# Kernel optimization log

Hardware: AMD Instinct MI355X
Metric: run time of the kernel (lower is better)

## Reference

```python
"""Hybrid bidirectional encoder trunk: 2 layers of macaron-SwiGLU + parallel head groups
(LongNet-style dilated sliding-window attention  ||  windowed GQA with per-head sink),
T5 relative-position bias shared by all layers, RMSNorm pre-norm, final RMSNorm.

Inputs:  x_prompt (BATCH, SEQ, D_MODEL), x_sample (DEC_BATCH, DEC_SEQ, D_MODEL), weights.
Outputs: (y_prompt (BATCH, SEQ, D_MODEL), y_sample (DEC_BATCH, DEC_SEQ, D_MODEL)).
"""
import jax, jax.numpy as jnp
from jax import lax
import numpy as np

D_MODEL = 1024
BATCH = 16
SEQ = 4096
DEPTH = 2
DEC_BATCH = 4
DEC_SEQ = 4096

HEAD_DIM = 64
N_HEADS_A = 8
N_HEADS_B = 8
N_KV_B = 2
MIX_WIDTH = (N_HEADS_A + N_HEADS_B) * HEAD_DIM
DILATED_PAIRS = ((128, 1), (512, 4), (2048, 16))
WINDOW_B = 128
D_FF = 2816
N_BUCKETS = 32
MAX_DISTANCE = 1024
EPS = 1e-6
NEG_INF = -1e30
IN_WIDTHS = (N_HEADS_A * HEAD_DIM, N_HEADS_A * HEAD_DIM, N_HEADS_A * HEAD_DIM,
             N_HEADS_B * HEAD_DIM, N_KV_B * HEAD_DIM, N_KV_B * HEAD_DIM)
W_IN_COLS = sum(IN_WIDTHS)


def rms_norm(x, g):
    x32 = x.astype(jnp.float32)
    y = x32 * lax.rsqrt(jnp.mean(x32 * x32, axis=-1, keepdims=True) + EPS)
    return (y * g.astype(jnp.float32)).astype(x.dtype)


def swiglu(x, w_gate, w_up, w_down):
    return (jax.nn.silu(x @ w_gate) * (x @ w_up)) @ w_down


def _rel_bucket(rel):
    nb = N_BUCKETS // 2
    max_exact = nb // 2
    n = np.abs(rel)
    large = max_exact + (np.log(np.maximum(n, 1).astype(np.float32) / max_exact)
                         / np.log(MAX_DISTANCE / max_exact) * (nb - max_exact)).astype(np.int32)
    large = np.minimum(large, nb - 1)
    return ((rel > 0).astype(np.int32) * nb + np.where(n < max_exact, n, large)).astype(np.int32)


def _band_bias(rel_table, head_lo, n_heads, win, dilation):
    qq = np.arange(win)[:, None]
    kk = np.arange(3 * win)[None, :]
    bucket = jnp.asarray(_rel_bucket((kk - win - qq) * dilation))
    b = rel_table[:, head_lo:head_lo + n_heads][bucket]
    return jnp.transpose(b, (2, 0, 1))


def band_attention(q, k, v, bias, win, sink=None):
    """Bidirectional banded attention |i-j| <= win, computed in blocks of win queries
    against the 3*win keys of the neighbouring blocks.
    q: (B, L, Hq, dh); k, v: (B, L, Hk, dh); bias: (Hq, win, 3win); sink: (Hq,) or None.
    Returns o (B, L, Hq, dh) and log-sum-exp (B, L, Hq) in float32."""
    B, L, Hq, dh = q.shape
    Hk = k.shape[2]
    G = Hq // Hk
    nblk = -(-L // win)
    Lp = nblk * win
    qp = jnp.pad(q, ((0, 0), (0, Lp - L), (0, 0), (0, 0))).reshape(B, nblk, win, Hk, G, dh)
    pad_kv = ((0, 0), (win, Lp - L + win), (0, 0), (0, 0))

    def blocks3(t):
        t = jnp.pad(t, pad_kv).reshape(B, nblk + 2, win, Hk, dh)
        return jnp.concatenate([t[:, :-2], t[:, 1:-1], t[:, 2:]], axis=2)

    kb, vb = blocks3(k), blocks3(v)
    s = jnp.einsum('bnqhgd,bnkhd->bnhgqk', qp, kb, preferred_element_type=jnp.float32) * (dh ** -0.5)
    s = s + bias.reshape(Hk, G, win, 3 * win).astype(jnp.float32)
    qq = np.arange(win)[:, None]
    kk = np.arange(3 * win)[None, :]
    band = np.abs(kk - win - qq) <= win
    kpos = np.arange(nblk)[:, None] * win + kk - win
    inside = (kpos >= 0) & (kpos < L)
    mask = jnp.asarray(band[None, :, :] & inside[:, None, :])
    s = jnp.where(mask[None, :, None, None], s, NEG_INF)
    m = jnp.max(s, axis=-1)
    if sink is not None:
        sink_l = sink.astype(jnp.float32).reshape(Hk, G, 1)
        m = jnp.maximum(m, sink_l)
    p = jnp.exp(s - m[..., None])
    denom = jnp.sum(p, axis=-1)
    if sink is not None:
        denom = denom + jnp.exp(sink_l - m)
    o = jnp.einsum('bnhgqk,bnkhd->bnqhgd', (p / denom[..., None]).astype(v.dtype), vb)
    o = o.reshape(B, Lp, Hq, dh)[:, :L]
    lse = jnp.transpose(m + jnp.log(denom), (0, 1, 4, 2, 3)).reshape(B, Lp, Hq)[:, :L]
    return o, lse


def dilated_attention(q, k, v, rel_table):
    """LongNet mixture of dilations, bidirectional: for each (window, dilation) pair every
    query attends to positions i + d*t, |d*t| <= window/2, keys gathered by stride
    (residue classes mod d); branch outputs combined with weights proportional to their
    softmax denominators. q, k, v: (B, S, H, dh)."""
    B, S, H, dh = q.shape
    outs, lses = [], []
    for window, d in DILATED_PAIRS:
        win = window // (2 * d)

        def to_sub(t):
            return jnp.transpose(t.reshape(B, S // d, d, H, dh), (0, 2, 1, 3, 4)).reshape(B * d, S // d, H, dh)

        bias = _band_bias(rel_table, 0, H, win, d)
        o, lse = band_attention(to_sub(q), to_sub(k), to_sub(v), bias, win)
        outs.append(jnp.transpose(o.reshape(B, d, S // d, H, dh), (0, 2, 1, 3, 4)).reshape(B, S, H, dh))
        lses.append(jnp.transpose(lse.reshape(B, d, S // d, H), (0, 2, 1, 3)).reshape(B, S, H))
    w = jax.nn.softmax(jnp.stack(lses, axis=0), axis=0)
    return jnp.einsum('ibsh,ibshd->bshd', w.astype(q.dtype), jnp.stack(outs, axis=0))


def encoder_layer(x, rel_table, ffn1_norm, ffn1_w_gate, ffn1_w_up, ffn1_w_down,
                  attn_norm, w_in, w_out, sink,
                  ffn2_norm, ffn2_w_gate, ffn2_w_up, ffn2_w_down):
    B, S, _ = x.shape
    x = x + 0.5 * swiglu(rms_norm(x, ffn1_norm), ffn1_w_gate, ffn1_w_up, ffn1_w_down)
    h = rms_norm(x, attn_norm)
    proj = h @ w_in
    offsets = np.cumsum(IN_WIDTHS)[:-1].tolist()
    qa, ka, va, qb, kb, vb = jnp.split(proj, offsets, axis=-1)
    qa = qa.reshape(B, S, N_HEADS_A, HEAD_DIM)
    ka = ka.reshape(B, S, N_HEADS_A, HEAD_DIM)
    va = va.reshape(B, S, N_HEADS_A, HEAD_DIM)
    qb = qb.reshape(B, S, N_HEADS_B, HEAD_DIM)
    kb = kb.reshape(B, S, N_KV_B, HEAD_DIM)
    vb = vb.reshape(B, S, N_KV_B, HEAD_DIM)
    oa = dilated_attention(qa, ka, va, rel_table)
    bias_b = _band_bias(rel_table, N_HEADS_A, N_HEADS_B, WINDOW_B, 1)
    ob, _ = band_attention(qb, kb, vb, bias_b, WINDOW_B, sink)
    o = jnp.concatenate([oa.reshape(B, S, -1), ob.reshape(B, S, -1)], axis=-1)
    x = x + o @ w_out
    x = x + 0.5 * swiglu(rms_norm(x, ffn2_norm), ffn2_w_gate, ffn2_w_up, ffn2_w_down)
    return x


def trunk(x, rel_table, ffn1_norm, ffn1_w_gate, ffn1_w_up, ffn1_w_down,
          attn_norm, w_in, w_out, sink,
          ffn2_norm, ffn2_w_gate, ffn2_w_up, ffn2_w_down, final_norm):
    for l in range(DEPTH):
        x = encoder_layer(x, rel_table, ffn1_norm[l], ffn1_w_gate[l], ffn1_w_up[l], ffn1_w_down[l],
                          attn_norm[l], w_in[l], w_out[l], sink[l],
                          ffn2_norm[l], ffn2_w_gate[l], ffn2_w_up[l], ffn2_w_down[l])
    return rms_norm(x, final_norm)


def setup_inputs(seed: int = 0) -> dict:
    key = jax.random.key(seed)
    ks = jax.random.split(key, 17)
    f32 = jnp.float32
    nrm = lambda k, shape, scale: jax.random.normal(k, shape, f32) * scale
    gain = lambda k, shape: 1.0 + 0.02 * jax.random.normal(k, shape, f32)
    return {
        'x_prompt': jax.random.normal(ks[0], (BATCH, SEQ, D_MODEL), f32),
        'x_sample': jax.random.normal(ks[1], (DEC_BATCH, DEC_SEQ, D_MODEL), f32),
        'rel_table': nrm(ks[2], (N_BUCKETS, N_HEADS_A + N_HEADS_B), 0.5),
        'ffn1_norm': gain(ks[3], (DEPTH, D_MODEL)),
        'ffn1_w_gate': nrm(ks[4], (DEPTH, D_MODEL, D_FF), D_MODEL ** -0.5),
        'ffn1_w_up': nrm(ks[5], (DEPTH, D_MODEL, D_FF), D_MODEL ** -0.5),
        'ffn1_w_down': nrm(ks[6], (DEPTH, D_FF, D_MODEL), D_FF ** -0.5),
        'attn_norm': gain(ks[7], (DEPTH, D_MODEL)),
        'w_in': nrm(ks[8], (DEPTH, D_MODEL, W_IN_COLS), D_MODEL ** -0.5),
        'w_out': nrm(ks[9], (DEPTH, MIX_WIDTH, D_MODEL), MIX_WIDTH ** -0.5),
        'sink': nrm(ks[10], (DEPTH, N_HEADS_B), 0.5),
        'ffn2_norm': gain(ks[11], (DEPTH, D_MODEL)),
        'ffn2_w_gate': nrm(ks[12], (DEPTH, D_MODEL, D_FF), D_MODEL ** -0.5),
        'ffn2_w_up': nrm(ks[13], (DEPTH, D_MODEL, D_FF), D_MODEL ** -0.5),
        'ffn2_w_down': nrm(ks[14], (DEPTH, D_FF, D_MODEL), D_FF ** -0.5),
        'final_norm': gain(ks[15], (D_MODEL,)),
    }


def reference(x_prompt, x_sample, rel_table, ffn1_norm, ffn1_w_gate, ffn1_w_up, ffn1_w_down,
              attn_norm, w_in, w_out, sink,
              ffn2_norm, ffn2_w_gate, ffn2_w_up, ffn2_w_down, final_norm):
    y_prompt = trunk(x_prompt, rel_table, ffn1_norm, ffn1_w_gate, ffn1_w_up, ffn1_w_down,
                     attn_norm, w_in, w_out, sink,
                     ffn2_norm, ffn2_w_gate, ffn2_w_up, ffn2_w_down, final_norm)
    y_sample = trunk(x_sample, rel_table, ffn1_norm, ffn1_w_gate, ffn1_w_up, ffn1_w_down,
                     attn_norm, w_in, w_out, sink,
                     ffn2_norm, ffn2_w_gate, ffn2_w_up, ffn2_w_down, final_norm)
    return (y_prompt, y_sample)
```

## Files before the change

kernel.hip:

```cpp
#include <hip/hip_runtime.h>
#include <hip/hip_cooperative_groups.h>
#include <cstdio>
#include <cstdint>
namespace cg = cooperative_groups;

#ifndef MK_PER_PHASE
#define MK_PER_PHASE 0
#endif

#define LAS __attribute__((address_space(3)))
typedef unsigned short bf16_t;
typedef short bf16x8 __attribute__((ext_vector_type(8)));
typedef float f32x4 __attribute__((ext_vector_type(4)));
typedef float f32x16 __attribute__((ext_vector_type(16)));
typedef unsigned u32x4 __attribute__((ext_vector_type(4)));
typedef unsigned u32x2 __attribute__((ext_vector_type(2)));
typedef short s16x4 __attribute__((ext_vector_type(4)));

constexpr int T = 81920, TP = 65536, DM = 1024, FF = 2816, NQKV = 2304, SEQ = 4096, NSEQ = 20;
constexpr float EPS = 1e-6f, LOG2E = 1.4426950408889634f;
constexpr float QSCALE = 0.125f * LOG2E;

constexpr size_t MiB = 1u << 20;
constexpr size_t WS_SS = 1 * MiB;
constexpr size_t WS_LSE = 4 * MiB;
constexpr size_t WS_W = 12 * MiB;
constexpr size_t W1_BYTES = (size_t)2 * FF * DM * 2, W2_BYTES = (size_t)DM * FF * 2, WIN_BYTES = (size_t)NQKV * DM * 2, WO_BYTES = (size_t)DM * DM * 2;
constexpr size_t WL_W1A = 0, WL_W2A = WL_W1A + W1_BYTES, WL_WIN = WL_W2A + W2_BYTES, WL_WO = WL_WIN + WIN_BYTES, WL_W1B = WL_WO + WO_BYTES, WL_W2B = WL_W1B + W1_BYTES, WL_BYTES = WL_W2B + W2_BYTES;
constexpr size_t WS_XB = 92 * MiB;
constexpr size_t WS_O = 252 * MiB;
constexpr size_t WS_H = 412 * MiB;
constexpr size_t WS_OP2 = 852 * MiB;
constexpr size_t WS_END = 932 * MiB;
static_assert(WS_W + 2 * WL_BYTES <= WS_XB, "weights fit");
constexpr size_t OP_BYTES = (size_t)T * 512 * 2;

namespace pg8 {
constexpr int BM = 256, BK = 64, HALF = 128, HTB = HALF * BK * 2, STAGE_BYTES = 8 * HTB, NXCD = 8, WGM = 8;
__host__ __device__ __forceinline__ int lds_byte(int r, int c) { const int st = (r >> 4) * 2 + (c >> 5), rr = r & 15, cc = c & 31, ob = rr * 64 + cc * 2; return st * 1024 + (ob ^ (((ob >> 9) & 1) << 5)); }
__host__ __device__ __forceinline__ void stage_rc(int b, int& R, int& C) { const int st = b / 1024, sb = b % 1024, swz = sb ^ (((sb >> 9) & 1) << 5); R = (st >> 1) * 16 + swz / 64; C = (st & 1) * 32 + (swz % 64) / 2; }
__host__ __device__ __forceinline__ int perm32(int rho) { const int n = rho >> 4, i = rho & 15; return 8 * (i >> 2) + 4 * n + (i & 3); }
struct Unit { int pm, pn; };
struct Gemm { const bf16_t* A; const bf16_t* Bt; int M, N, K; };
struct StaticOrder {
    int nM, nN, nwg, G, c;
    __device__ void init(int M, int N, int G_, int c_) { nM = M / BM; nN = N / BM; nwg = nM * nN; G = G_; c = c_; }
    __device__ bool next(int i, Unit& u) const {
        const long L = (long)i * G + c; if (L >= nwg) return false;
        int wgid = (int)L; { const int q = nwg / NXCD, r = nwg % NXCD, xcd = wgid % NXCD, off = wgid / NXCD; wgid = (xcd < r ? xcd * (q + 1) : r * (q + 1) + (xcd - r) * q) + off; }
        const int nig = WGM * nN, gid = wgid / nig, fm = gid * WGM, gsz = (nM - fm) < WGM ? (nM - fm) : WGM;
        u.pm = fm + ((wgid % nig) % gsz); u.pn = (wgid % nig) / gsz; return true;
    }
};
__device__ __forceinline__ unsigned cvt_pk_bf16(float lo, float hi) { unsigned r; asm volatile("v_cvt_pk_bf16_f32 %0, %1, %2" : "=v"(r) : "v"(lo), "v"(hi)); return r; }

struct EpiSwiGLU {
    static constexpr bool PERM = true;
    bf16_t* H; const float* ss;
    __device__ __forceinline__ void operator()(const f32x4 (&acc)[2][2][4][2], const Unit& u, int wr, int wc, int fr, int fq) const {
        const int row0 = u.pm * BM + wr * 64 + fr; const int col0 = u.pn * 128 + wc * 32 + 8 * fq;
#pragma unroll
        for (int ai = 0; ai < 2; ++ai)
#pragma unroll
            for (int m = 0; m < 4; ++m) {
                const int row = row0 + ai * HALF + m * 16;
                const float rs = __builtin_amdgcn_rsqf(ss[row] * (1.0f / 1024.0f) + EPS);
                float hv[8];
#pragma unroll
                for (int n = 0; n < 2; ++n)
#pragma unroll
                    for (int j = 0; j < 4; ++j) {
                        const float g = acc[ai][0][m][n][j] * rs, up = acc[ai][1][m][n][j] * rs;
                        const float e = __builtin_amdgcn_exp2f(-g * LOG2E);
                        hv[n * 4 + j] = g * __builtin_amdgcn_rcpf(1.0f + e) * up;
                    }
                u32x4 w; w.x = cvt_pk_bf16(hv[0], hv[1]); w.y = cvt_pk_bf16(hv[2], hv[3]); w.z = cvt_pk_bf16(hv[4], hv[5]); w.w = cvt_pk_bf16(hv[6], hv[7]);
                *(u32x4*)(H + (size_t)row * FF + col0) = w;
            }
    }
};
struct EpiQKV {
    static constexpr bool PERM = true;
    bf16_t* P; const float* ss;
    __device__ __forceinline__ void operator()(const f32x4 (&acc)[2][2][4][2], const Unit& u, int wr, int wc, int fr, int fq) const {
        const int row0 = u.pm * BM + wr * 64 + fr; const int col0 = u.pn * BM + wc * 32 + 8 * fq;
        const float cs = (u.pn < 2 || u.pn == 6 || u.pn == 7) ? QSCALE : 1.0f;
#pragma unroll
        for (int ai = 0; ai < 2; ++ai)
#pragma unroll
            for (int m = 0; m < 4; ++m) {
                const int row = row0 + ai * HALF + m * 16;
                const float rs = __builtin_amdgcn_rsqf(ss[row] * (1.0f / 1024.0f) + EPS) * cs;
#pragma unroll
                for (int bj = 0; bj < 2; ++bj) {
                    const f32x4 v0 = acc[ai][bj][m][0] * rs, v1 = acc[ai][bj][m][1] * rs;
                    u32x4 w; w.x = cvt_pk_bf16(v0[0], v0[1]); w.y = cvt_pk_bf16(v0[2], v0[3]); w.z = cvt_pk_bf16(v1[0], v1[1]); w.w = cvt_pk_bf16(v1[2], v1[3]);
                    *(u32x4*)(P + (size_t)row * NQKV + col0 + bj * HALF) = w;
                }
            }
    }
};
struct EpiRes {
    static constexpr bool PERM = true;
    const float* srcA; const float* srcB; float* out; bf16_t* xb; float* ssn; float alpha;
    __device__ __forceinline__ void operator()(const f32x4 (&acc)[2][2][4][2], const Unit& u, int wr, int wc, int fr, int fq) const {
        const int row0 = u.pm * BM + wr * 64 + fr; const int col0 = u.pn * BM + wc * 32 + 8 * fq;
#pragma unroll
        for (int ai = 0; ai < 2; ++ai)
#pragma unroll
            for (int m = 0; m < 4; ++m) {
                const int row = row0 + ai * HALF + m * 16;
                const float* src = (row >= TP) ? srcB + (size_t)(row - TP) * DM : srcA + (size_t)row * DM;
                const size_t off = (size_t)row * DM + col0;
                float s = 0.f;
#pragma unroll
                for (int bj = 0; bj < 2; ++bj) {
                    f32x4 a = *(const f32x4*)(src + col0 + bj * HALF), b = *(const f32x4*)(src + col0 + bj * HALF + 4);
                    a = a + acc[ai][bj][m][0] * alpha; b = b + acc[ai][bj][m][1] * alpha;
                    *(f32x4*)(out + off + bj * HALF) = a; *(f32x4*)(out + off + bj * HALF + 4) = b;
                    u32x4 w; w.x = cvt_pk_bf16(a[0], a[1]); w.y = cvt_pk_bf16(a[2], a[3]); w.z = cvt_pk_bf16(b[0], b[1]); w.w = cvt_pk_bf16(b[2], b[3]);
                    *(u32x4*)(xb + off + bj * HALF) = w;
                    s += (a[0] * a[0] + a[1] * a[1]) + (a[2] * a[2] + a[3] * a[3]) + (b[0] * b[0] + b[1] * b[1]) + (b[2] * b[2] + b[3] * b[3]);
                }
                s += __shfl_xor(s, 16); s += __shfl_xor(s, 32);
                if (fq == 0) atomicAdd(ssn + row, s);
                asm volatile("" ::: "memory");
            }
    }
};

template <class Epi, class Sched>
__device__ __forceinline__ void gemm_phase(LAS unsigned char* lds, const int tid, const Gemm g, const Sched& S, const Epi& E) {
    const int wid = __builtin_amdgcn_readfirstlane(tid >> 6), lane = tid & 63, wr = wid >> 2, wc = wid & 3, fr = lane & 15, fq = lane >> 4;
    const int K = g.K, nt = K / BK;
    unsigned voffA[2], voffB[2];
#pragma unroll
    for (int i = 0; i < 2; ++i) { int R, C; stage_rc(tid * 16 + i * 8192, R, C); const int Rb = Epi::PERM ? ((R & ~31) + perm32(R & 31)) : R;
        voffA[i] = (unsigned)(R * K + C) * 2u; voffB[i] = (unsigned)(Rb * K + C) * 2u; }
    const size_t kstep = (size_t)(BK * 2);
    const size_t hstep = (size_t)HALF * K * 2;
    const size_t tstep = 2 * hstep;
    const unsigned ldsw = (unsigned)wid * 1024u;
    const int aoff = lds_byte(wr * 64 + fr, fq * 8), boff = lds_byte(wc * 32 + fr, fq * 8);
#define PG8_SA(b, h) (((b) * 2 + (h)) * HTB)
#define PG8_SB(b, h) ((4 + (b) * 2 + (h)) * HTB)
#define PG8_STAGE(bufoff, gbase, voff) do { _Pragma("unroll") for (int _i = 0; _i < 2; ++_i) \
        __builtin_amdgcn_global_load_lds((const unsigned*)((const char*)(gbase) + (voff)[_i]), (LAS unsigned*)(lds + (bufoff) + ldsw + _i * 8192), 16, 0, 0); } while (0)
#define PG8_LDA(dst, b, h) do { _Pragma("unroll") for (int m = 0; m < 4; ++m) _Pragma("unroll") for (int k = 0; k < 2; ++k) dst[m][k] = *(const LAS bf16x8*)(lds + PG8_SA(b, h) + aoff + m * 2048 + k * 1024); } while (0)
#define PG8_LDB(dst, b, h) do { _Pragma("unroll") for (int n = 0; n < 2; ++n) _Pragma("unroll") for (int k = 0; k < 2; ++k) dst[n][k] = *(const LAS bf16x8*)(lds + PG8_SB(b, h) + boff + n * 2048 + k * 1024); } while (0)
#define PG8_MMA(ai, bj, At, Bt) do { __builtin_amdgcn_s_setprio(1); _Pragma("unroll") for (int m = 0; m < 4; ++m) _Pragma("unroll") for (int n = 0; n < 2; ++n) _Pragma("unroll") for (int k = 0; k < 2; ++k) \
        acc[ai][bj][m][n] = __builtin_amdgcn_mfma_f32_16x16x32_bf16(Bt[n][k], At[m][k], acc[ai][bj][m][n], 0, 0, 0); __builtin_amdgcn_s_setprio(0); } while (0)
#define PG8_WAIT_V(n) asm volatile("s_waitcnt vmcnt(" #n ")" ::: "memory")
#define PG8_WAIT_L(n) asm volatile("s_waitcnt lgkmcnt(" #n ")" ::: "memory")
#define PG8_BAR __builtin_amdgcn_s_barrier()
#define PG8_SCHED __builtin_amdgcn_sched_barrier(0)
    Unit cur, nxt; int ui = 0;
    if (!S.next(0, cur)) return;
    f32x4 acc[2][2][4][2];
#pragma unroll
    for (int a = 0; a < 2; ++a)
#pragma unroll
        for (int b = 0; b < 2; ++b)
#pragma unroll
            for (int m = 0; m < 4; ++m)
#pragma unroll
                for (int n = 0; n < 2; ++n) acc[a][b][m][n] = (f32x4){0.f, 0.f, 0.f, 0.f};
    bf16x8 At[4][2], B0[2][2], B1[2][2];
    const char* cA = (const char*)g.A + (size_t)cur.pm * tstep; const char* cB = (const char*)g.Bt + (size_t)cur.pn * tstep;
    PG8_STAGE(PG8_SB(0, 0), cB, voffB); PG8_STAGE(PG8_SB(0, 1), cB + hstep, voffB); PG8_STAGE(PG8_SA(0, 0), cA, voffA); PG8_STAGE(PG8_SA(0, 1), cA + hstep, voffA);
    if (wr == 1) PG8_BAR;
    PG8_WAIT_V(2); PG8_BAR;
    PG8_STAGE(PG8_SB(1, 0), cB + kstep, voffB); PG8_STAGE(PG8_SA(1, 0), cA + kstep, voffA); PG8_STAGE(PG8_SB(1, 1), cB + hstep + kstep, voffB);
    PG8_WAIT_V(6); PG8_BAR;
    for (;;) {
        const bool has_next = S.next(ui + 1, nxt);
        const char* nA = has_next ? (const char*)g.A + (size_t)nxt.pm * tstep : cA; const char* nB = has_next ? (const char*)g.Bt + (size_t)nxt.pn * tstep : cB;
        for (int t = 0; t < nt; t += 2) {
            const bool last = (t == nt - 2);
            const char* a1 = cA + (size_t)(t + 1) * kstep;
            const char* a2 = last ? nA : cA + (size_t)(t + 2) * kstep; const char* b2 = last ? nB : cB + (size_t)(t + 2) * kstep;
            const char* a3 = a2 + kstep; const char* b3 = b2 + kstep;
            PG8_LDB(B0, 0, 0); PG8_LDB(B1, 0, 1); PG8_SCHED; PG8_LDA(At, 0, 0); PG8_STAGE(PG8_SA(1, 1), a1 + hstep, voffA);
            PG8_WAIT_V(8); PG8_WAIT_L(0); PG8_BAR; PG8_MMA(0, 0, At, B0); PG8_MMA(0, 1, At, B1); PG8_BAR; PG8_SCHED;
            PG8_LDA(At, 0, 1); PG8_STAGE(PG8_SB(0, 0), b2, voffB); PG8_STAGE(PG8_SB(0, 1), b2 + hstep, voffB); PG8_STAGE(PG8_SA(0, 0), a2, voffA);
            PG8_WAIT_V(8); PG8_WAIT_L(0); PG8_BAR; PG8_MMA(1, 0, At, B0); PG8_MMA(1, 1, At, B1); PG8_BAR; PG8_SCHED;
            PG8_LDB(B0, 1, 0); PG8_LDB(B1, 1, 1); PG8_SCHED; PG8_LDA(At, 1, 0); PG8_STAGE(PG8_SA(0, 1), a2 + hstep, voffA);
            PG8_WAIT_V(8); PG8_WAIT_L(0); PG8_BAR; PG8_MMA(0, 0, At, B0); PG8_MMA(0, 1, At, B1); PG8_BAR; PG8_SCHED;
            PG8_LDA(At, 1, 1); PG8_STAGE(PG8_SB(1, 0), b3, voffB); PG8_STAGE(PG8_SB(1, 1), b3 + hstep, voffB); PG8_STAGE(PG8_SA(1, 0), a3, voffA);
            PG8_WAIT_V(8); PG8_WAIT_L(0); PG8_BAR; PG8_MMA(1, 0, At, B0); PG8_MMA(1, 1, At, B1); PG8_BAR; PG8_SCHED;
        }
        if (wr == 0) PG8_BAR;
        E(acc, cur, wr, wc, fr, fq);
        if (!has_next) break;
#pragma unroll
        for (int a = 0; a < 2; ++a)
#pragma unroll
            for (int b = 0; b < 2; ++b)
#pragma unroll
                for (int m = 0; m < 4; ++m)
#pragma unroll
                    for (int n = 0; n < 2; ++n) acc[a][b][m][n] = (f32x4){0.f, 0.f, 0.f, 0.f};
        cur = nxt; cA = nA; cB = nB; ++ui;
        if (wr == 1) PG8_BAR;
    }
    PG8_WAIT_V(0);
    PG8_BAR;
#undef PG8_SA
#undef PG8_SB
#undef PG8_STAGE
#undef PG8_LDA
#undef PG8_LDB
#undef PG8_MMA
#undef PG8_WAIT_V
#undef PG8_WAIT_L
#undef PG8_BAR
#undef PG8_SCHED
}
}

__device__ __forceinline__ float wave_sum(float v) {
#pragma unroll
    for (int o = 1; o < 64; o <<= 1) v += __shfl_xor(v, o);
    return v;
}
__device__ __forceinline__ unsigned pk2(float lo, float hi) { return pg8::cvt_pk_bf16(lo, hi); }
__device__ __forceinline__ int rel_bucket(int rel) {
    const int n = rel < 0 ? -rel : rel;
    const int v = n < 8 ? n : 8 + (n >= 15) + (n >= 27) + (n >= 50) + (n >= 91) + (n >= 166) + (n >= 305) + (n >= 559);
    return (rel > 0 ? 16 : 0) + v;
}

__device__ __forceinline__ void transpose_item(const float* W, int K, int N, const float* gain, bf16_t* WT, int mode, LAS float* scr, int item, int lane) {
    const int nblk = N / 32, kb = item / nblk, nb = item % nblk, k0 = 64 * kb, n0 = 32 * nb;
#pragma unroll 8
    for (int i = 0; i < 32; ++i) { const int kk = 2 * i + (lane >> 5); float w = W[(size_t)(k0 + kk) * N + n0 + (lane & 31)]; if (gain) w *= gain[k0 + kk]; scr[kk * 33 + (lane & 31)] = w; }
    asm volatile("s_waitcnt lgkmcnt(0)" ::: "memory");
    const int c = lane & 7;
    const int d0 = (mode == 0) ? n0 : ((n0 >> 7) * 256 + (n0 & 127) + (mode == 2 ? 128 : 0));
#pragma unroll
    for (int j = 0; j < 4; ++j) { const int n = (lane >> 3) + 8 * j; const LAS float* s = scr + (8 * c) * 33 + n;
        u32x4 o; o.x = pk2(s[0 * 33], s[1 * 33]); o.y = pk2(s[2 * 33], s[3 * 33]); o.z = pk2(s[4 * 33], s[5 * 33]); o.w = pk2(s[6 * 33], s[7 * 33]);
        *(u32x4*)(WT + (size_t)(d0 + n) * K + k0 + 8 * c) = o; }
    asm volatile("s_waitcnt lgkmcnt(0)" ::: "memory");
}

constexpr int ATT_TB_OFF = 73728, ATT_TB_N = 384;
constexpr int ATT_V_OFF = 36864;
template <bool DIL>
__device__ __forceinline__ void attn_unit(LAS unsigned char* lds, const int tid, const bf16_t* proj, const float* rel, const float* sink, bf16_t* obuf, unsigned char* ws, int u) {
    constexpr int PPK = DIL ? 32 : 8;
    constexpr int NIT = DIL ? 4 : 1;
    constexpr int KS = DIL ? 528 : 144;
    constexpr int VS = DIL ? 576 : 192;
    constexpr int WIN = DIL ? 64 : 128;
    constexpr int KFIRST = -WIN;
    constexpr int NCH = DIL ? 3 : 5;
    const int lane = tid & 63, wid = __builtin_amdgcn_readfirstlane(tid >> 6);
    const int hl = wid >> 1, qh = wid & 1, r = lane & 31, h = lane >> 5;
    int b, br = 0, sh = 0, rho = 0, q0, Ls, qcol, kcol, vcol, bhead, ocol; bf16_t* op; long ostride;
    if (DIL) {
        const int hg = u & 1, blk = (u >> 1) & 63, rest = u >> 7; br = rest % 3; b = rest / 3; sh = 2 * br;
        const int nb = 64 >> sh; rho = blk >> (6 - sh); q0 = 64 * (blk & (nb - 1)); Ls = SEQ >> sh;
        qcol = hg * 256; kcol = 512 + hg * 256; vcol = 1024 + hg * 256; bhead = hg * 4; ocol = hg * 256;
        op = (br == 2) ? (bf16_t*)(ws + WS_OP2) : (bf16_t*)(ws + WS_XB + (size_t)br * OP_BYTES); ostride = 512;
    } else {
        const int kvh = u & 1, tile = (u >> 1) & 63; b = u >> 7; q0 = 64 * tile; Ls = SEQ;
        qcol = 1536 + kvh * 256; kcol = 2048 + kvh * 64; vcol = 2176 + kvh * 64; bhead = 8 + kvh * 4; ocol = 512 + kvh * 256;
        op = obuf; ostride = 1024;
    }
    const int d = 1 << sh;
    const size_t tok0 = (size_t)b * SEQ + rho;
    const size_t tstride = (size_t)d * NQKV;
    LAS float* tb = (LAS float*)(lds + ATT_TB_OFF);
    __syncthreads();
    for (int e = tid; e < 4 * ATT_TB_N; e += 512) {
        const int hh = e / ATT_TB_N, idx = e % ATT_TB_N, delta = idx - 191;
        float v = -1e30f;
        if (delta >= -WIN && delta <= WIN) v = rel[rel_bucket(delta * d) * 16 + bhead + hh] * LOG2E;
        tb[e] = v;
    }
    bf16x8 qf[4];
    {
        const bf16_t* qrow = proj + (tok0 + (size_t)(q0 + 32 * qh + r) * d) * NQKV + qcol + hl * 64 + 8 * h;
#pragma unroll
        for (int s = 0; s < 4; ++s) qf[s] = *(const bf16x8*)(qrow + 16 * s);
    }
    int c_lo = 0, c_hi = NCH - 1;
    while (q0 + KFIRST + 64 * c_lo < 0) ++c_lo;
    while (q0 + KFIRST + 64 * c_hi >= Ls) --c_hi;
    u32x4 kreg[NIT], vreg[NIT];
    const bf16_t* kbase = proj + tok0 * NQKV;
#define ATT_PREFETCH(c) do { const int ks0 = q0 + KFIRST + 64 * (c); _Pragma("unroll") for (int i = 0; i < NIT; ++i) { const int p = tid + 512 * i, key = p / PPK, hc = p % PPK; \
        const bf16_t* src = kbase + (size_t)(ks0 + key) * tstride + hc * 8; kreg[i] = *(const u32x4*)(src + kcol); vreg[i] = *(const u32x4*)(src + vcol); } } while (0)
    ATT_PREFETCH(c_lo);
    float m_run, l_run;
    if (DIL) { m_run = -1e30f; l_run = 0.f; } else { m_run = sink[(bhead - 8) + hl] * LOG2E; l_run = (h == 0) ? 1.0f : 0.0f; }
    f32x16 o0, o1;
#pragma unroll
    for (int i = 0; i < 16; ++i) { o0[i] = 0.f; o1[i] = 0.f; }
    const int hlk = DIL ? hl : 0;
    const LAS unsigned char* kread = lds + r * KS + hlk * 128 + 16 * h;
    const LAS unsigned char* vread = lds + ATT_V_OFF + (4 * h + ((lane & 15) >> 2)) * VS + (hlk * 64 + 16 * ((lane >> 4) & 1) + 4 * (lane & 3)) * 2;
    for (int c = c_lo; c <= c_hi; ++c) {
        __syncthreads();
#pragma unroll
        for (int i = 0; i < NIT; ++i) { const int p = tid + 512 * i, key = p / PPK, hc = p % PPK;
            *(LAS u32x4*)(lds + key * KS + hc * 16) = kreg[i]; *(LAS u32x4*)(lds + ATT_V_OFF + key * VS + hc * 16) = vreg[i]; }
        __syncthreads();
        if (c < c_hi) ATT_PREFETCH(c + 1);
        f32x16 x0, x1;
#pragma unroll
        for (int i = 0; i < 16; ++i) { x0[i] = 0.f; x1[i] = 0.f; }
#pragma unroll
        for (int s = 0; s < 4; ++s) {
            const bf16x8 a0 = *(const LAS bf16x8*)(kread + s * 32), a1 = *(const LAS bf16x8*)(kread + 32 * KS + s * 32);
            x0 = __builtin_amdgcn_mfma_f32_32x32x16_bf16(a0, qf[s], x0, 0, 0, 0);
            x1 = __builtin_amdgcn_mfma_f32_32x32x16_bf16(a1, qf[s], x1, 0, 0, 0);
        }
        const LAS float* tbp = tb + hl * ATT_TB_N + (KFIRST + 64 * c + 191 + 4 * h - 32 * qh - r);
        float mx = -1e30f;
#pragma unroll
        for (int i = 0; i < 16; ++i) { const int ko = (i & 3) + 8 * (i >> 2); x0[i] += tbp[ko]; x1[i] += tbp[32 + ko]; mx = fmaxf(mx, fmaxf(x0[i], x1[i])); }
        mx = fmaxf(mx, __shfl_xor(mx, 32));
        const float m_new = fmaxf(m_run, mx), alpha = __builtin_amdgcn_exp2f(m_run - m_new); m_run = m_new;
        float rsum = 0.f;
#pragma unroll
        for (int i = 0; i < 16; ++i) { x0[i] = __builtin_amdgcn_exp2f(x0[i] - m_new); x1[i] = __builtin_amdgcn_exp2f(x1[i] - m_new); rsum += x0[i] + x1[i]; }
        l_run = l_run * alpha + rsum;
#pragma unroll
        for (int i = 0; i < 16; ++i) { o0[i] *= alpha; o1[i] *= alpha; }
#pragma unroll
        for (int kb = 0; kb < 2; ++kb)
#pragma unroll
            for (int s = 0; s < 2; ++s) {
                u32x4 pw;
                if (kb == 0) { pw.x = pk2(x0[8 * s + 0], x0[8 * s + 1]); pw.y = pk2(x0[8 * s + 2], x0[8 * s + 3]); pw.z = pk2(x0[8 * s + 4], x0[8 * s + 5]); pw.w = pk2(x0[8 * s + 6], x0[8 * s + 7]); }
                else         { pw.x = pk2(x1[8 * s + 0], x1[8 * s + 1]); pw.y = pk2(x1[8 * s + 2], x1[8 * s + 3]); pw.z = pk2(x1[8 * s + 4], x1[8 * s + 5]); pw.w = pk2(x1[8 * s + 6], x1[8 * s + 7]); }
                const bf16x8 pb = __builtin_bit_cast(bf16x8, pw);
                const LAS unsigned char* vp = vread + (32 * kb + 16 * s) * VS;
                const s16x4 lo0 = __builtin_bit_cast(s16x4, __builtin_amdgcn_ds_read_tr16_b64_v4i16((LAS s16x4*)(vp)));
                const s16x4 hi0 = __builtin_bit_cast(s16x4, __builtin_amdgcn_ds_read_tr16_b64_v4i16((LAS s16x4*)(vp + 8 * VS)));
                const s16x4 lo1 = __builtin_bit_cast(s16x4, __builtin_amdgcn_ds_read_tr16_b64_v4i16((LAS s16x4*)(vp + 64)));
                const s16x4 hi1 = __builtin_bit_cast(s16x4, __builtin_amdgcn_ds_read_tr16_b64_v4i16((LAS s16x4*)(vp + 64 + 8 * VS)));
                const bf16x8 va0 = (bf16x8){lo0[0], lo0[1], lo0[2], lo0[3], hi0[0], hi0[1], hi0[2], hi0[3]};
                const bf16x8 va1 = (bf16x8){lo1[0], lo1[1], lo1[2], lo1[3], hi1[0], hi1[1], hi1[2], hi1[3]};
                o0 = __builtin_amdgcn_mfma_f32_32x32x16_bf16(va0, pb, o0, 0, 0, 0);
                o1 = __builtin_amdgcn_mfma_f32_32x32x16_bf16(va1, pb, o1, 0, 0, 0);
            }
    }
#undef ATT_PREFETCH
    const float l_tot = l_run + __shfl_xor(l_run, 32);
    const float inv = 1.0f / l_tot;
    const size_t tok = tok0 + (size_t)(q0 + 32 * qh + r) * d;
    bf16_t* orow = op + tok * ostride + ocol + hl * 64 + 4 * h;
#pragma unroll
    for (int g4 = 0; g4 < 4; ++g4) {
        u32x2 w0, w1;
        w0.x = pk2(o0[4 * g4 + 0] * inv, o0[4 * g4 + 1] * inv); w0.y = pk2(o0[4 * g4 + 2] * inv, o0[4 * g4 + 3] * inv);
        w1.x = pk2(o1[4 * g4 + 0] * inv, o1[4 * g4 + 1] * inv); w1.y = pk2(o1[4 * g4 + 2] * inv, o1[4 * g4 + 3] * inv);
        *(u32x2*)(orow + 8 * g4) = w0; *(u32x2*)(orow + 32 + 8 * g4) = w1;
    }
    if (DIL && h == 0) { float* lse = (float*)(ws + WS_LSE); lse[((size_t)br * T + tok) * 8 + bhead + hl] = m_run + __builtin_amdgcn_logf(l_tot); }
}

struct Args { const float* in[16]; float* out; unsigned char* ws; int ph_lo, ph_hi, coop, pad; };
constexpr int LDS_BYTES = 147456;
constexpr int N_PHASES = 18;

__global__ void __launch_bounds__(512, 2) fwd_mega(Args args) {
    extern __shared__ __attribute__((aligned(16))) unsigned char lds_raw[];
    LAS unsigned char* lds = (LAS unsigned char*)lds_raw;
    cg::grid_group grid = cg::this_grid();
    const int ph_hi = args.ph_hi, coop = args.coop;
    for (int ph = args.ph_lo; ph < ph_hi; ++ph) {
        int tid = threadIdx.x; asm volatile("" : "+v"(tid));
        int bidx = blockIdx.x; asm volatile("" : "+s"(bidx));
        const __attribute__((address_space(4))) Args* ap = (const __attribute__((address_space(4))) Args*)__builtin_amdgcn_kernarg_segment_ptr(); asm volatile("" : "+s"(ap));
        const int lane = tid & 63, wave = __builtin_amdgcn_readfirstlane(tid >> 6);
        const int G = gridDim.x, gw = bidx * 8 + wave, NGW = G * 8;
        unsigned char* ws = ap->ws;
        float* ssb = (float*)(ws + WS_SS);
        bf16_t* XB = (bf16_t*)(ws + WS_XB); bf16_t* OB = (bf16_t*)(ws + WS_O); bf16_t* HB = (bf16_t*)(ws + WS_H);
        float* out = ap->out;
        if (ph == 0) {
            LAS float* scr = (LAS float*)(lds + wave * 16384);
            constexpr int I_GU = (DM / 64) * (FF / 32), I_DN = (FF / 64) * (DM / 32), I_IN = (DM / 64) * (NQKV / 32), I_WO = (DM / 64) * (DM / 32);
            constexpr int I_LAYER = 4 * I_GU + 2 * I_DN + I_IN + I_WO;
            for (int it = gw; it < 2 * I_LAYER; it += NGW) {
                const int l = it / I_LAYER; int rr = it % I_LAYER;
                unsigned char* wl = ws + WS_W + (size_t)l * WL_BYTES;
                if (rr < I_GU) { transpose_item(ap->in[4] + (size_t)l * DM * FF, DM, FF, ap->in[3] + l * DM, (bf16_t*)(wl + WL_W1A), 1, scr, rr, lane); continue; } rr -= I_GU;
                if (rr < I_GU) { transpose_item(ap->in[5] + (size_t)l * DM * FF, DM, FF, ap->in[3] + l * DM, (bf16_t*)(wl + WL_W1A), 2, scr, rr, lane); continue; } rr -= I_GU;
                if (rr < I_DN) { transpose_item(ap->in[6] + (size_t)l * FF * DM, FF, DM, nullptr, (bf16_t*)(wl + WL_W2A), 0, scr, rr, lane); continue; } rr -= I_DN;
                if (rr < I_GU) { transpose_item(ap->in[12] + (size_t)l * DM * FF, DM, FF, ap->in[11] + l * DM, (bf16_t*)(wl + WL_W1B), 1, scr, rr, lane); continue; } rr -= I_GU;
                if (rr < I_GU) { transpose_item(ap->in[13] + (size_t)l * DM * FF, DM, FF, ap->in[11] + l * DM, (bf16_t*)(wl + WL_W1B), 2, scr, rr, lane); continue; } rr -= I_GU;
                if (rr < I_DN) { transpose_item(ap->in[14] + (size_t)l * FF * DM, FF, DM, nullptr, (bf16_t*)(wl + WL_W2B), 0, scr, rr, lane); continue; } rr -= I_DN;
                if (rr < I_IN) { transpose_item(ap->in[8] + (size_t)l * DM * NQKV, DM, NQKV, ap->in[7] + l * DM, (bf16_t*)(wl + WL_WIN), 0, scr, rr, lane); continue; } rr -= I_IN;
                transpose_item(ap->in[9] + (size_t)l * DM * DM, DM, DM, nullptr, (bf16_t*)(wl + WL_WO), 0, scr, rr, lane);
            }
            for (int row = gw; row < T; row += NGW) {
                const float* src = (row >= TP) ? ap->in[1] + (size_t)(row - TP) * DM : ap->in[0] + (size_t)row * DM;
                const f32x4* xr = (const f32x4*)src + lane; f32x4 v[4]; float s = 0.f;
#pragma unroll
                for (int j = 0; j < 4; ++j) { v[j] = xr[64 * j]; s += (v[j][0] * v[j][0] + v[j][1] * v[j][1]) + (v[j][2] * v[j][2] + v[j][3] * v[j][3]); }
                s = wave_sum(s);
                u32x2* o8 = (u32x2*)(XB + (size_t)row * DM) + lane;
#pragma unroll
                for (int j = 0; j < 4; ++j) { u32x2 w; w.x = pk2(v[j][0], v[j][1]); w.y = pk2(v[j][2], v[j][3]); o8[64 * j] = w; }
                if (lane == 0) ssb[row] = s;
            }
            for (int i = bidx * 512 + tid; i < 6 * T; i += G * 512) ssb[T + i] = 0.f;
        } else if (ph == N_PHASES - 1) {
            const float* ss = ssb + 6 * (size_t)T; const float* gf = ap->in[15];
            f32x4 gv[4];
#pragma unroll
            for (int j = 0; j < 4; ++j) gv[j] = ((const f32x4*)gf)[lane + 64 * j];
            for (int row = gw; row < T; row += NGW) {
                const float rs = __builtin_amdgcn_rsqf(ss[row] * (1.0f / 1024.0f) + EPS);
                f32x4* xr = (f32x4*)(out + (size_t)row * DM) + lane;
#pragma unroll
                for (int j = 0; j < 4; ++j) { f32x4 v = xr[64 * j]; v = v * rs * gv[j]; xr[64 * j] = v; }
            }
        } else {
            const int l = (ph - 1) >> 3, k = (ph - 1) & 7;
            unsigned char* wl = ws + WS_W + (size_t)l * WL_BYTES;
            if (k == 0 || k == 6) {
                const float* ss = ssb + (size_t)(3 * l + (k == 0 ? 0 : 2)) * T;
                pg8::Gemm g{XB, (const bf16_t*)(wl + (k == 0 ? WL_W1A : WL_W1B)), T, 2 * FF, DM};
                pg8::StaticOrder S; S.init(T, 2 * FF, G, bidx);
                pg8::EpiSwiGLU E{HB, ss};
                pg8::gemm_phase<pg8::EpiSwiGLU, pg8::StaticOrder>(lds, tid, g, S, E);
            } else if (k == 1 || k == 7 || k == 5) {
                const bool first = (l == 0 && k == 1);
                const float* sA = first ? ap->in[0] : out; const float* sB = first ? ap->in[1] : out + (size_t)TP * DM;
                float* ssn = ssb + (size_t)(3 * l + (k == 1 ? 1 : (k == 5 ? 2 : 3))) * T;
                if (k == 5) {
                    pg8::Gemm g{OB, (const bf16_t*)(wl + WL_WO), T, DM, DM};
                    pg8::StaticOrder S; S.init(T, DM, G, bidx);
                    pg8::EpiRes E{sA, sB, out, XB, ssn, 1.0f};
                    pg8::gemm_phase<pg8::EpiRes, pg8::StaticOrder>(lds, tid, g, S, E);
                } else {
                    pg8::Gemm g{HB, (const bf16_t*)(wl + (k == 1 ? WL_W2A : WL_W2B)), T, DM, FF};
                    pg8::StaticOrder S; S.init(T, DM, G, bidx);
                    pg8::EpiRes E{sA, sB, out, XB, ssn, 0.5f};
                    pg8::gemm_phase<pg8::EpiRes, pg8::StaticOrder>(lds, tid, g, S, E);
                }
            } else if (k == 2) {
                const float* ss = ssb + (size_t)(3 * l + 1) * T;
                pg8::Gemm g{XB, (const bf16_t*)(wl + WL_WIN), T, NQKV, DM};
                pg8::StaticOrder S; S.init(T, NQKV, G, bidx);
                pg8::EpiQKV E{HB, ss};
                pg8::gemm_phase<pg8::EpiQKV, pg8::StaticOrder>(lds, tid, g, S, E);
            } else if (k == 3) {
                const float* rel = ap->in[2]; const float* sink = ap->in[10] + l * 8;
                for (int i = bidx; i < 2560 + 7680; i += G) {
                    if (i < 2560) attn_unit<false>(lds, tid, HB, rel, sink, OB, ws, i);
                    else attn_unit<true>(lds, tid, HB, rel, sink, OB, ws, i - 2560);
                }
                __syncthreads();
            } else {
                const float* lse = (const float*)(ws + WS_LSE);
                const bf16_t* p0 = (const bf16_t*)(ws + WS_XB); const bf16_t* p1 = (const bf16_t*)(ws + WS_XB + OP_BYTES); const bf16_t* p2 = (const bf16_t*)(ws + WS_OP2);
                for (size_t idx = (size_t)bidx * 512 + tid; idx < (size_t)T * 64; idx += (size_t)G * 512) {
                    const size_t tok = idx >> 6; const int hd = (int)(idx >> 3) & 7, c8 = (int)idx & 7;
                    const float l0 = lse[tok * 8 + hd], l1 = lse[((size_t)T + tok) * 8 + hd], l2 = lse[((size_t)2 * T + tok) * 8 + hd];
                    const float mx = fmaxf(l0, fmaxf(l1, l2));
                    float w0 = __builtin_amdgcn_exp2f(l0 - mx), w1 = __builtin_amdgcn_exp2f(l1 - mx), w2 = __builtin_amdgcn_exp2f(l2 - mx);
                    const float inv = 1.0f / (w0 + w1 + w2); w0 *= inv; w1 *= inv; w2 *= inv;
                    const size_t off = tok * 512 + hd * 64 + c8 * 8;
                    const u32x4 a = *(const u32x4*)(p0 + off), bq = *(const u32x4*)(p1 + off), cq = *(const u32x4*)(p2 + off);
                    u32x4 o;
#pragma unroll
                    for (int j = 0; j < 4; ++j) {
                        const float a_lo = __uint_as_float(a[j] << 16), a_hi = __uint_as_float(a[j] & 0xffff0000u);
                        const float b_lo = __uint_as_float(bq[j] << 16), b_hi = __uint_as_float(bq[j] & 0xffff0000u);
                        const float c_lo = __uint_as_float(cq[j] << 16), c_hi = __uint_as_float(cq[j] & 0xffff0000u);
                        o[j] = pk2(w0 * a_lo + w1 * b_lo + w2 * c_lo, w0 * a_hi + w1 * b_hi + w2 * c_hi);
                    }
                    *(u32x4*)(OB + tok * 1024 + hd * 64 + c8 * 8) = o;
                }
            }
        }
        if (ph + 1 < ph_hi) { if (coop) grid.sync(); }
    }
}

extern "C" void kernel_launch(void* const* d_in, const int* in_sizes, int n_in, void* d_out, int out_size, void* d_ws, size_t ws_size, hipStream_t stream) {
    static int grid = 0;
    if (grid == 0) {
        if (n_in != 16 || out_size != T * DM || ws_size < WS_END) { fprintf(stderr, "kernel_launch: unexpected shapes (n_in %d out %d ws %zu)\n", n_in, out_size, ws_size); grid = -1; return; }
        int dev = 0, cus = 0, per_cu = 0;
        hipGetDevice(&dev); hipDeviceGetAttribute(&cus, hipDeviceAttributeMultiprocessorCount, dev);
        if (hipFuncSetAttribute((const void*)fwd_mega, hipFuncAttributeMaxDynamicSharedMemorySize, LDS_BYTES) != hipSuccess) { fprintf(stderr, "kernel_launch: hipFuncSetAttribute failed\n"); grid = -1; return; }
        if (hipOccupancyMaxActiveBlocksPerMultiprocessor(&per_cu, (const void*)fwd_mega, 512, LDS_BYTES) != hipSuccess || per_cu < 1) per_cu = 1;
        (void)hipGetLastError();
        grid = cus * per_cu;
    }
    if (grid < 0) return;
    Args a{};
    for (int i = 0; i < 16; ++i) a.in[i] = (const float*)d_in[i];
    a.out = (float*)d_out; a.ws = (unsigned char*)d_ws;
#if MK_PER_PHASE
    for (int ph = 0; ph < N_PHASES; ++ph) {
        a.ph_lo = ph; a.ph_hi = ph + 1; a.coop = 0;
        hipLaunchKernelGGL(fwd_mega, dim3(grid), dim3(512), LDS_BYTES, stream, a);
    }
#else
    a.ph_lo = 0; a.ph_hi = N_PHASES; a.coop = 1;
    void* kargs[] = {&a};
    hipError_t e = hipLaunchCooperativeKernel((const void*)fwd_mega, dim3(grid), dim3(512), kargs, LDS_BYTES, stream);
    if (e != hipSuccess) fprintf(stderr, "cooperative launch failed: %s (grid %d)\n", hipGetErrorString(e), grid);
#endif
}
```

Baseline: 8.622 ms.

## Replace cooperative grid.sync with hierarchical per-XCD atomic barrier

Swaps the cooperative-groups grid barrier between phases for a custom two-level barrier. Blocks first synchronise within their XCD via agent-scope atomic counters, then one leader per XCD joins a top-level counter. Counters are zeroed in phase 0, and the first sync still uses grid.sync to register each block's XCD. The aim is to cut cross-die atomic traffic and barrier latency across the 17 inter-phase syncs. In exchange it adds a spin/timeout path and relies on XCC_ID register reads and relaxed atomics plus fences being correct for memory ordering.

```diff
diff --git a/kernel.hip b/kernel.hip
--- a/kernel.hip
+++ b/kernel.hip
@@ -31,7 +31,9 @@
 constexpr size_t WS_O = 252 * MiB;
 constexpr size_t WS_H = 412 * MiB;
 constexpr size_t WS_OP2 = 852 * MiB;
-constexpr size_t WS_END = 932 * MiB;
+constexpr size_t WS_BAR = 932 * MiB;
+constexpr size_t WS_END = 933 * MiB;
+constexpr int LDS_BARST_OFF = 131072 + 512;
 static_assert(WS_W + 2 * WL_BYTES <= WS_XB, "weights fit");
 constexpr size_t OP_BYTES = (size_t)T * 512 * 2;
 
@@ -218,6 +220,75 @@
 }
 }
 
+#define XB_TMO      128
+#define XB_XCNT(j)  (256  + 64 * (j))
+#define XB_XSUB(j)  (1280 + 64 * (j))
+#define XB_XGEN(j)  (2304 + 64 * (j))
+#define XB_TOP      3328
+#define XB_TOPGEN   3392
+#define XCD_BAR_WORDS 3456
+#define XB_SPIN_CAP (1u << 18)
+
+__device__ __forceinline__ unsigned xb_ld(unsigned* p)              { return __hip_atomic_load(p, __ATOMIC_RELAXED, __HIP_MEMORY_SCOPE_AGENT); }
+__device__ __forceinline__ unsigned xb_add(unsigned* p, unsigned v) { return __hip_atomic_fetch_add(p, v, __ATOMIC_RELAXED, __HIP_MEMORY_SCOPE_AGENT); }
+__device__ __forceinline__ unsigned xb_xcc_id() { return (unsigned)__builtin_amdgcn_s_getreg((3 << 11) | 20) & 0xFu; }
+#define XB_SPIN(cond, bar) do { unsigned _sp = 0; while (cond) { __builtin_amdgcn_s_sleep(1); \
+    if ((++_sp & 255u) == 0u) { if (xb_ld(&(bar)[XB_TMO])) break; if (_sp > XB_SPIN_CAP) { atomicAdd(&(bar)[XB_TMO], 1u); break; } } } } while (0)
+
+struct XcdBarrier {
+    unsigned* bar; unsigned x;
+    volatile LAS unsigned* st;
+};
+
+__device__ __forceinline__ XcdBarrier xcd_barrier_post(unsigned* bar, volatile LAS unsigned* st) {
+    XcdBarrier b; b.bar = bar; b.x = xb_xcc_id(); b.st = st;
+    if (threadIdx.x == 0) (void)xb_add(&bar[XB_XCNT(b.x)], 1u);
+    return b;
+}
+__device__ __forceinline__ void xcd_barrier_complete(unsigned* bar, unsigned x, unsigned& nloc, unsigned& nx) {
+    const unsigned G = gridDim.x * gridDim.y * gridDim.z;
+    unsigned sum, cnt, mine, sp = 0u;
+    for (;;) {
+        sum = 0u; cnt = 0u; mine = 0u;
+#pragma unroll
+        for (unsigned j = 0; j < 16; ++j) { const unsigned c = xb_ld(&bar[XB_XCNT(j)]); sum += c; cnt += (c > 0u) ? 1u : 0u; mine = (j == x) ? c : mine; }
+        if (sum == G) break;
+        __builtin_amdgcn_s_sleep(1);
+        if ((++sp & 255u) == 0u) { if (xb_ld(&bar[XB_TMO])) break; if (sp > XB_SPIN_CAP) { atomicAdd(&bar[XB_TMO], 1u); break; } }
+    }
+    nloc = mine > 0u ? mine : 1u; nx = cnt > 0u ? cnt : 1u;
+}
+
+__device__ __forceinline__ void xcd_barrier(const XcdBarrier& b) {
+    asm volatile("s_waitcnt vmcnt(0)" ::: "memory");
+    __syncthreads();
+    if (threadIdx.x == 0) {
+        unsigned* bar = b.bar;
+        __builtin_amdgcn_s_waitcnt(0);
+        unsigned nloc = b.st[0], nx = b.st[1];
+        if (nloc == 0u) { xcd_barrier_complete(bar, b.x, nloc, nx); b.st[0] = nloc; b.st[1] = nx; }
+        const unsigned old = xb_add(&bar[XB_XSUB(b.x)], 1u);
+        const unsigned gen = old / nloc;
+        if (old + 1u == (gen + 1u) * nloc) {
+            __builtin_amdgcn_fence(__ATOMIC_RELEASE, "agent");
+            asm volatile("s_waitcnt vmcnt(0)" ::: "memory");
+            const unsigned og = xb_add(&bar[XB_TOP], 1u);
+            const unsigned tg = og / nx;
+            if (og + 1u == (tg + 1u) * nx) xb_add(&bar[XB_TOPGEN], 1u);
+            else XB_SPIN(xb_ld(&bar[XB_TOPGEN]) == tg, bar);
+            __builtin_amdgcn_fence(__ATOMIC_ACQUIRE, "agent");
+            xb_add(&bar[XB_XGEN(b.x)], 1u);
+            asm volatile("s_waitcnt vmcnt(0)" ::: "memory");
+        } else {
+            XB_SPIN(xb_ld(&bar[XB_XGEN(b.x)]) == gen, bar);
+            __builtin_amdgcn_fence(__ATOMIC_ACQUIRE, "agent");
+            asm volatile("s_waitcnt vmcnt(0)" ::: "memory");
+        }
+    }
+    __syncthreads();
+}
+
+
 __device__ __forceinline__ float wave_sum(float v) {
 #pragma unroll
     for (int o = 1; o < 64; o <<= 1) v += __shfl_xor(v, o);
@@ -372,6 +443,10 @@
     LAS unsigned char* lds = (LAS unsigned char*)lds_raw;
     cg::grid_group grid = cg::this_grid();
     const int ph_hi = args.ph_hi, coop = args.coop;
+    if (threadIdx.x < 2) ((LAS unsigned*)(lds + LDS_BARST_OFF))[threadIdx.x] = 0u;
+    __syncthreads();
+    XcdBarrier xbar; xbar.bar = (unsigned*)(args.ws + WS_BAR); xbar.x = 0; xbar.st = (volatile LAS unsigned*)(lds + LDS_BARST_OFF);
+    bool posted = false;
     for (int ph = args.ph_lo; ph < ph_hi; ++ph) {
         int tid = threadIdx.x; asm volatile("" : "+v"(tid));
         int bidx = blockIdx.x; asm volatile("" : "+s"(bidx));
@@ -410,6 +485,7 @@
                 if (lane == 0) ssb[row] = s;
             }
             for (int i = bidx * 512 + tid; i < 6 * T; i += G * 512) ssb[T + i] = 0.f;
+            if (bidx == 0) { unsigned* bw = (unsigned*)(ws + WS_BAR); for (int i = tid; i < XCD_BAR_WORDS; i += 512) bw[i] = 0u; }
         } else if (ph == N_PHASES - 1) {
             const float* ss = ssb + 6 * (size_t)T; const float* gf = ap->in[15];
             f32x4 gv[4];
@@ -481,7 +557,10 @@
                 }
             }
         }
-        if (ph + 1 < ph_hi) { if (coop) grid.sync(); }
+        if (ph + 1 < ph_hi && coop) {
+            if (!posted) { grid.sync(); xbar = xcd_barrier_post((unsigned*)(args.ws + WS_BAR), (volatile LAS unsigned*)(lds + LDS_BARST_OFF)); posted = true; }
+            else xcd_barrier(xbar);
+        }
     }
 }
 
```

After: 8.449 ms. 2.0% less time.
